# Kernel optimization log

Hardware: AMD Instinct MI355X
Metric: run time of the kernel (lower is better)

The kernel has to match this reference:

```python
"""Hybrid bidirectional encoder block (DEPTH layers) with parallel gated token mixers.

Per layer (pre-RMSNorm, plain residual adds):
  x <- x + 1/2 * SwiGLU_1(RMSNorm(x))                    (macaron half-step, before mixing)
  h  = RMSNorm(x)
  one combined input projection h @ w_in -> columns partitioned into
     [NA q | NA k | NA v | diff q(2 maps) | diff k(2 maps) | diff v | memory q]
  branch A: 2-D neighbourhood attention over the (ROWS x GRID_W) token grid,
            window min(8,ROWS) x 16 clamped inside the grid, learned per-head 2-D relative bias
  branch B: differential attention (two softmax maps, A1 - lambda*A2) with bidirectional ALiBi,
            per-head RMSNorm, scaled by (1 - lambda_init)
  branch C: cross-attention (4 heads) into 256 memory tokens (RMSNorm(mem) -> K/V)
  each branch projected to D_MODEL, merged by per-channel sigmoid gates from h, one output projection
  x <- x + W_out(sum_i g_i * y_i)
  x <- x + 1/2 * SwiGLU_2(RMSNorm(x))                    (macaron half-step, after mixing)
final RMSNorm.

Inputs: x (BATCH, SEQ, D_MODEL) f32, mem (BATCH, 256, D_MODEL) f32, per-layer weights stacked on a
leading DEPTH axis. Output: (BATCH, SEQ, D_MODEL).
"""
import math
import jax, jax.numpy as jnp
from jax import lax

D_MODEL = 1024
BATCH = 8
SEQ = 2048
DEPTH = 1

GRID_W = 64
NA_HEADS = 8
NA_HEAD_DIM = 64
NA_WIN_ROWS = 8
NA_WIN_COLS = 16
DIFF_HEADS = 4
DIFF_QK_DIM = 64
DIFF_V_DIM = 2 * DIFF_QK_DIM
Q_BLOCK = 128
MEM_TOKENS = 256
MEM_HEADS = 4
MEM_HEAD_DIM = 128
D_FF = 2816
N_BRANCH = 3
NORM_EPS = 1e-6

NA_WIDTH = NA_HEADS * NA_HEAD_DIM
DIFF_QK_WIDTH = DIFF_HEADS * 2 * DIFF_QK_DIM
DIFF_V_WIDTH = DIFF_HEADS * DIFF_V_DIM
MEM_WIDTH = MEM_HEADS * MEM_HEAD_DIM
IN_WIDTH = 3 * NA_WIDTH + 2 * DIFF_QK_WIDTH + DIFF_V_WIDTH + MEM_WIDTH


def rmsnorm(x, g):
    xf = x.astype(jnp.float32)
    y = xf * lax.rsqrt(jnp.mean(xf * xf, axis=-1, keepdims=True) + NORM_EPS)
    return (y * g.astype(jnp.float32)).astype(x.dtype)


def swiglu(x, w_gate, w_up, w_down):
    return (jax.nn.silu(x @ w_gate) * (x @ w_up)) @ w_down


def neighbourhood_attention(q, k, v, rpb):
    """q,k,v: (B,S,H,d); rpb: (H, 2*NA_WIN_ROWS-1, 2*NA_WIN_COLS-1). Returns (B,S,H*d)."""
    b, s, h, d = q.shape
    rows = s // GRID_W
    wr = min(NA_WIN_ROWS, rows)
    wc = min(NA_WIN_COLS, GRID_W)
    to_grid = lambda t: t.reshape(b, rows, GRID_W, h, d).transpose(0, 3, 1, 2, 4)
    qg, kg, vg = to_grid(q), to_grid(k), to_grid(v)
    cols = jnp.arange(GRID_W)
    col_start = jnp.clip(cols - wc // 2, 0, GRID_W - wc)
    col_idx = col_start[:, None] + jnp.arange(wc)[None, :]
    dc = col_idx - cols[:, None] + (NA_WIN_COLS - 1)
    row_ids = jnp.arange(rows)
    row_start = jnp.clip(row_ids - wr // 2, 0, rows - wr)
    scale = d ** -0.5

    def one_row(args):
        q_row, r, rs = args
        k_band = lax.dynamic_slice_in_dim(kg, rs, wr, axis=2)
        v_band = lax.dynamic_slice_in_dim(vg, rs, wr, axis=2)
        k_win = k_band[:, :, :, col_idx, :]
        v_win = v_band[:, :, :, col_idx, :]
        logits = jnp.einsum('bhqd,bhrqcd->bhqrc', q_row, k_win).astype(jnp.float32) * scale
        dr = rs + jnp.arange(wr) - r + (NA_WIN_ROWS - 1)
        bias = rpb[:, dr[None, :, None], dc[:, None, :]]
        logits = logits + bias.astype(jnp.float32)[None]
        p = jax.nn.softmax(logits.reshape(b, h, GRID_W, wr * wc), axis=-1)
        p = p.reshape(b, h, GRID_W, wr, wc).astype(v.dtype)
        return jnp.einsum('bhqrc,bhrqcd->bhqd', p, v_win)

    out = lax.map(one_row, (qg.transpose(2, 0, 1, 3, 4), row_ids, row_start))
    return out.transpose(1, 0, 3, 2, 4).reshape(b, s, h * d)


def differential_attention(q1, q2, k1, k2, v, lam, slopes):
    """q*,k*: (B,H,S,dk); v: (B,H,S,dv); lam scalar f32; slopes (H,). Returns (B,H,S,dv)."""
    b, h, s, dk = q1.shape
    dv = v.shape[-1]
    nb = s // Q_BLOCK
    scale = dk ** -0.5
    kpos = jnp.arange(s).astype(jnp.float32)

    def one_block(args):
        i, q1b, q2b = args
        qpos = (i * Q_BLOCK + jnp.arange(Q_BLOCK)).astype(jnp.float32)
        alibi = -slopes[:, None, None] * jnp.abs(qpos[:, None] - kpos[None, :])[None]
        p1 = jax.nn.softmax(jnp.einsum('bhqd,bhkd->bhqk', q1b, k1).astype(jnp.float32) * scale + alibi, axis=-1)
        p2 = jax.nn.softmax(jnp.einsum('bhqd,bhkd->bhqk', q2b, k2).astype(jnp.float32) * scale + alibi, axis=-1)
        w = (p1 - lam * p2).astype(v.dtype)
        return jnp.einsum('bhqk,bhkd->bhqd', w, v)

    blk = lambda t: t.reshape(b, h, nb, Q_BLOCK, dk).transpose(2, 0, 1, 3, 4)
    out = lax.map(one_block, (jnp.arange(nb), blk(q1), blk(q2)))
    return out.transpose(1, 2, 0, 3, 4).reshape(b, h, s, dv)


def memory_attention(q, k, v):
    """q: (B,S,H,d); k,v: (B,M,H,d). Returns (B,S,H*d)."""
    b, s, h, d = q.shape
    logits = jnp.einsum('bshd,bmhd->bhsm', q, k).astype(jnp.float32) * (d ** -0.5)
    p = jax.nn.softmax(logits, axis=-1).astype(v.dtype)
    return jnp.einsum('bhsm,bmhd->bshd', p, v).reshape(b, s, h * d)


def setup_inputs(seed: int = 0) -> dict:
    key = jax.random.key(seed)
    ks = jax.random.split(key, 32)
    f32 = jnp.float32
    nrm = lambda k, shape, scale: jax.random.normal(k, shape, f32) * scale
    gain = lambda k, shape: 1.0 + 0.05 * jax.random.normal(k, shape, f32)
    L, D = DEPTH, D_MODEL
    return {
        "x": jax.random.normal(ks[0], (BATCH, SEQ, D), f32),
        "mem": jax.random.normal(ks[1], (BATCH, MEM_TOKENS, D), f32),
        "ffn1_norm": gain(ks[2], (L, D)),
        "ffn1_w_gate": nrm(ks[3], (L, D, D_FF), D ** -0.5),
        "ffn1_w_up": nrm(ks[4], (L, D, D_FF), D ** -0.5),
        "ffn1_w_down": nrm(ks[5], (L, D_FF, D), D_FF ** -0.5),
        "mix_norm": gain(ks[6], (L, D)),
        "w_in": nrm(ks[7], (L, D, IN_WIDTH), D ** -0.5),
        "na_rpb": nrm(ks[8], (L, NA_HEADS, 2 * NA_WIN_ROWS - 1, 2 * NA_WIN_COLS - 1), 0.1),
        "diff_lambda_q1": nrm(ks[9], (L, DIFF_QK_DIM), 0.1),
        "diff_lambda_k1": nrm(ks[10], (L, DIFF_QK_DIM), 0.1),
        "diff_lambda_q2": nrm(ks[11], (L, DIFF_QK_DIM), 0.1),
        "diff_lambda_k2": nrm(ks[12], (L, DIFF_QK_DIM), 0.1),
        "diff_subln": gain(ks[13], (L, DIFF_V_DIM)),
        "mem_norm": gain(ks[14], (L, D)),
        "w_mem_kv": nrm(ks[15], (L, D, 2 * MEM_WIDTH), D ** -0.5),
        "w_gate": nrm(ks[16], (L, D, N_BRANCH * D), D ** -0.5),
        "b_gate": nrm(ks[17], (L, N_BRANCH * D), 0.01),
        "w_br_na": nrm(ks[18], (L, NA_WIDTH, D), NA_WIDTH ** -0.5),
        "w_br_diff": nrm(ks[19], (L, DIFF_V_WIDTH, D), DIFF_V_WIDTH ** -0.5),
        "w_br_mem": nrm(ks[20], (L, MEM_WIDTH, D), MEM_WIDTH ** -0.5),
        "w_out": nrm(ks[21], (L, D, D), D ** -0.5),
        "ffn2_norm": gain(ks[22], (L, D)),
        "ffn2_w_gate": nrm(ks[23], (L, D, D_FF), D ** -0.5),
        "ffn2_w_up": nrm(ks[24], (L, D, D_FF), D ** -0.5),
        "ffn2_w_down": nrm(ks[25], (L, D_FF, D), D_FF ** -0.5),
        "final_norm": gain(ks[26], (D,)),
    }


def reference(x, mem, ffn1_norm, ffn1_w_gate, ffn1_w_up, ffn1_w_down, mix_norm, w_in, na_rpb,
              diff_lambda_q1, diff_lambda_k1, diff_lambda_q2, diff_lambda_k2, diff_subln,
              mem_norm, w_mem_kv, w_gate, b_gate, w_br_na, w_br_diff, w_br_mem, w_out,
              ffn2_norm, ffn2_w_gate, ffn2_w_up, ffn2_w_down, final_norm):
    b, s, d_model = x.shape
    m = mem.shape[1]
    slopes = jnp.asarray([2.0 ** (-8.0 * (i + 1) / DIFF_HEADS) for i in range(DIFF_HEADS)], jnp.float32)
    o_nq = 0
    o_nk = o_nq + NA_WIDTH
    o_nv = o_nk + NA_WIDTH
    o_dq = o_nv + NA_WIDTH
    o_dk = o_dq + DIFF_QK_WIDTH
    o_dv = o_dk + DIFF_QK_WIDTH
    o_mq = o_dv + DIFF_V_WIDTH

    for l in range(DEPTH):
        x = x + 0.5 * swiglu(rmsnorm(x, ffn1_norm[l]), ffn1_w_gate[l], ffn1_w_up[l], ffn1_w_down[l])

        h = rmsnorm(x, mix_norm[l])
        proj = h @ w_in[l]

        na_shape = (b, s, NA_HEADS, NA_HEAD_DIM)
        na_q = proj[..., o_nq:o_nk].reshape(na_shape)
        na_k = proj[..., o_nk:o_nv].reshape(na_shape)
        na_v = proj[..., o_nv:o_dq].reshape(na_shape)
        y_na = neighbourhood_attention(na_q, na_k, na_v, na_rpb[l]) @ w_br_na[l]

        dq = proj[..., o_dq:o_dk].reshape(b, s, DIFF_HEADS, 2, DIFF_QK_DIM).transpose(3, 0, 2, 1, 4)
        dk = proj[..., o_dk:o_dv].reshape(b, s, DIFF_HEADS, 2, DIFF_QK_DIM).transpose(3, 0, 2, 1, 4)
        dv = proj[..., o_dv:o_mq].reshape(b, s, DIFF_HEADS, DIFF_V_DIM).transpose(0, 2, 1, 3)
        lam_init = 0.8 - 0.6 * math.exp(-0.3 * l)
        lam = (jnp.exp(jnp.sum(diff_lambda_q1[l].astype(jnp.float32) * diff_lambda_k1[l].astype(jnp.float32)))
               - jnp.exp(jnp.sum(diff_lambda_q2[l].astype(jnp.float32) * diff_lambda_k2[l].astype(jnp.float32)))
               + lam_init)
        o_diff = differential_attention(dq[0], dq[1], dk[0], dk[1], dv, lam, slopes)
        o_diff = rmsnorm(o_diff, diff_subln[l]) * (1.0 - lam_init)
        o_diff = o_diff.transpose(0, 2, 1, 3).reshape(b, s, DIFF_V_WIDTH)
        y_diff = o_diff @ w_br_diff[l]

        mq = proj[..., o_mq:].reshape(b, s, MEM_HEADS, MEM_HEAD_DIM)
        mkv = rmsnorm(mem, mem_norm[l]) @ w_mem_kv[l]
        mk = mkv[..., :MEM_WIDTH].reshape(b, m, MEM_HEADS, MEM_HEAD_DIM)
        mv = mkv[..., MEM_WIDTH:].reshape(b, m, MEM_HEADS, MEM_HEAD_DIM)
        y_mem = memory_attention(mq, mk, mv) @ w_br_mem[l]

        g = jax.nn.sigmoid((h @ w_gate[l] + b_gate[l]).astype(jnp.float32)).astype(h.dtype)
        g = g.reshape(b, s, N_BRANCH, d_model)
        merged = g[:, :, 0] * y_na + g[:, :, 1] * y_diff + g[:, :, 2] * y_mem
        x = x + merged @ w_out[l]

        x = x + 0.5 * swiglu(rmsnorm(x, ffn2_norm[l]), ffn2_w_gate[l], ffn2_w_up[l], ffn2_w_down[l])

    return rmsnorm(x, final_norm)
```

## Files before the change

kernel.hip:

```cpp
#include <hip/hip_runtime.h>
#include <hip/hip_cooperative_groups.h>
#include <cstdio>
#include <cstdint>
namespace cg = cooperative_groups;

#ifndef MK_N_LAUNCHES
#define MK_N_LAUNCHES 1
#endif

#ifndef PROBE_DUP
#define PROBE_DUP 0
#endif
#ifndef PROBE_SYNCS
#define PROBE_SYNCS 0
#endif
#define DUPF(k) (1 + ((PROBE_DUP >> (k)) & 1))

#define LAS __attribute__((address_space(3)))
#define DEV __device__ __forceinline__
typedef unsigned short bf16_t;
typedef short bf16x8 __attribute__((ext_vector_type(8)));
typedef short s16x4 __attribute__((ext_vector_type(4)));
typedef float f32x2 __attribute__((ext_vector_type(2)));
typedef float f32x4 __attribute__((ext_vector_type(4)));
// ... 284 lines not shown

DEV void transpose_item(const float* W, int K, int N, bf16_t* WT, int k0, int n0, int dst_row0, const float* gain, float cscale, LAS float* scr, int lane) {
    float wv[32];
#pragma unroll
    for (int i = 0; i < 32; ++i) wv[i] = __builtin_nontemporal_load(W + (size_t)(k0 + 2 * i + (lane >> 5)) * N + n0 + (lane & 31));
    const int c = lane & 7;
    f32x4 g0 = {cscale, cscale, cscale, cscale}, g1 = g0;
    if (gain) { g0 = *(const f32x4*)(gain + k0 + 8 * c) * cscale; g1 = *(const f32x4*)(gain + k0 + 8 * c + 4) * cscale; }
#pragma unroll
    for (int i = 0; i < 32; ++i) scr[(2 * i + (lane >> 5)) * 33 + (lane & 31)] = wv[i];
    asm volatile("s_waitcnt lgkmcnt(0)" ::: "memory");
#pragma unroll
    for (int j = 0; j < 4; ++j) { const int n = (lane >> 3) + 8 * j; const LAS float* s = scr + (8 * c) * 33 + n;
        u32x4 o; o.x = cvtpk(s[0 * 33] * g0[0], s[1 * 33] * g0[1]); o.y = cvtpk(s[2 * 33] * g0[2], s[3 * 33] * g0[3]); o.z = cvtpk(s[4 * 33] * g1[0], s[5 * 33] * g1[1]); o.w = cvtpk(s[6 * 33] * g1[2], s[7 * 33] * g1[3]);
        *(u32x4*)(WT + (size_t)(dst_row0 + n) * K + k0 + 8 * c) = o; }
    asm volatile("s_waitcnt lgkmcnt(0)" ::: "memory");
}
template <int MODE>
DEV void transpose_matrix(const float* W, int K, int N, bf16_t* WT, int row_off, const float* gain, LAS float* scr, int gw, int ngw, int lane) {
    const int nblk = N / 32, nitems = (K / 64) * nblk;
    for (int it0 = gw; it0 < DUPF(0) * nitems; it0 += ngw) {
        const int it = it0 >= nitems ? it0 - nitems : it0;
        const int kb = it / nblk, nb = it % nblk, n0 = 32 * nb;
        const int dr = MODE == 0 ? row_off + n0 : 256 * (n0 >> 7) + 128 * (MODE - 1) + (n0 & 127);
        transpose_item(W, K, N, WT, 64 * kb, n0, dr, gain, 1.0f, scr, lane);
    }
}
DEV void rowv_to_bf16(const f32x4 (&v)[4], bf16_t* orow, float* ssq_row, int lane) {
    float s = 0.f;
#pragma unroll
    for (int j = 0; j < 4; ++j) s += (v[j][0] * v[j][0] + v[j][1] * v[j][1]) + (v[j][2] * v[j][2] + v[j][3] * v[j][3]);
    s = wave_sum(s);
    u32x2* o8 = (u32x2*)orow + lane;
#pragma unroll
    for (int j = 0; j < 4; ++j) { u32x2 w; w.x = cvtpk(v[j][0], v[j][1]); w.y = cvtpk(v[j][2], v[j][3]); o8[64 * j] = w; }
    if (lane < 16) ssq_row[lane] = lane == 0 ? s : 0.f;
}

#define MFMA32(a, b, c) __builtin_amdgcn_mfma_f32_32x32x16_bf16((a), (b), (c), 0, 0, 0)
typedef short v4i16_t __attribute__((ext_vector_type(4)));
DEV s16x4 vtr(const LAS char* p) { return __builtin_bit_cast(s16x4, __builtin_amdgcn_ds_read_tr16_b64_v4i16((LAS v4i16_t*)p)); }
DEV int crow(int r, int hi) { return (r & 3) + 8 * (r >> 2) + 4 * hi; }
constexpr float NEG_BIG = -3.0e38f;

constexpr int ALDS_V = 0, ALDS_K = 36864, ALDS_X = 70656;
static_assert(ALDS_X + 65536 <= 131072 + 8192, "attention LDS");

template <int NCH> DEV void tile_gload(u32x4 (&st)[NCH / 8], const char* g, size_t gp, int tid) {
#pragma unroll
    for (int i = 0; i < NCH / 8; ++i) { const int c = tid + NTHR * i, row = c / NCH, ch = c % NCH; st[i] = *(const u32x4*)(g + (size_t)row * gp + ch * 16); }
}
template <int NCH, int PITCH> DEV void tile_swrite(const u32x4 (&st)[NCH / 8], LAS char* l, int tid) {
#pragma unroll
    for (int i = 0; i < NCH / 8; ++i) { const int c = tid + NTHR * i, row = c / NCH, ch = c % NCH; *(LAS u32x4*)(l + row * PITCH + ch * 16) = st[i]; }
}
template <int DK, int KP> DEV void qk_tile(f32x16& p0, f32x16& p1, const LAS char* Kt, const bf16x8 (&qf)[DK / 16], int r32, int hi) {
    const LAS char* ka = Kt + r32 * KP + hi * 16;
#pragma unroll
    for (int r = 0; r < 16; ++r) { p0[r] = 0.f; p1[r] = 0.f; }
#pragma unroll
    for (int ks = 0; ks < DK / 16; ++ks) {
        const bf16x8 a0 = *(const LAS bf16x8*)(ka + ks * 32), a1 = *(const LAS bf16x8*)(ka + 32 * KP + ks * 32);
        p0 = MFMA32(a0, qf[ks], p0); p1 = MFMA32(a1, qf[ks], p1);
    }
}
template <int DV, int VP> DEV void softmax_pv(f32x16& p0, f32x16& p1, f32x16 (&o)[DV / 32], float& m, float& l, const LAS char* Vt, int lane) {
    float mx = fmaxf(p0[0], p1[0]);
#pragma unroll
    for (int r = 1; r < 16; ++r) mx = fmaxf(mx, fmaxf(p0[r], p1[r]));
    mx = fmaxf(mx, __shfl_xor(mx, 32));
    const float mnew = fmaxf(m, mx), alpha = __builtin_amdgcn_exp2f(m - mnew);
    m = mnew; float s = 0.f;
#pragma unroll
    for (int r = 0; r < 16; ++r) { p0[r] = __builtin_amdgcn_exp2f(p0[r] - mnew); p1[r] = __builtin_amdgcn_exp2f(p1[r] - mnew); s += p0[r] + p1[r]; }
    l = l * alpha + s;
    if (__any(alpha != 1.0f)) {
#pragma unroll
        for (int d = 0; d < DV / 32; ++d)
#pragma unroll
            for (int r = 0; r < 16; ++r) o[d][r] *= alpha;
    }
    const int hi = lane >> 5;
    const LAS char* va = Vt + (4 * hi + ((lane & 15) >> 2)) * VP + (16 * ((lane >> 4) & 1) + 4 * (lane & 3)) * 2;
#pragma unroll
    for (int s4 = 0; s4 < 4; ++s4) {
        u32x4 pw;
        if (s4 == 0) { pw.x = cvtpk(p0[0], p0[1]); pw.y = cvtpk(p0[2], p0[3]); pw.z = cvtpk(p0[4], p0[5]); pw.w = cvtpk(p0[6], p0[7]); }
        else if (s4 == 1) { pw.x = cvtpk(p0[8], p0[9]); pw.y = cvtpk(p0[10], p0[11]); pw.z = cvtpk(p0[12], p0[13]); pw.w = cvtpk(p0[14], p0[15]); }
        else if (s4 == 2) { pw.x = cvtpk(p1[0], p1[1]); pw.y = cvtpk(p1[2], p1[3]); pw.z = cvtpk(p1[4], p1[5]); pw.w = cvtpk(p1[6], p1[7]); }
        else { pw.x = cvtpk(p1[8], p1[9]); pw.y = cvtpk(p1[10], p1[11]); pw.z = cvtpk(p1[12], p1[13]); pw.w = cvtpk(p1[14], p1[15]); }
        const bf16x8 pf = __builtin_bit_cast(bf16x8, pw);
#pragma unroll
        for (int d = 0; d < DV / 32; ++d) {
            const s16x4 lo = vtr(va + (16 * s4) * VP + d * 64), hh = vtr(va + (16 * s4 + 8) * VP + d * 64);
            const bf16x8 vf = __builtin_shufflevector(lo, hh, 0, 1, 2, 3, 4, 5, 6, 7);
            o[d] = MFMA32(vf, pf, o[d]);
        }
    }
}
template <int DV> DEV void store_ot(const f32x16 (&o)[DV / 32], float inv, bf16_t* orow, int hi) {
#pragma unroll
    for (int d = 0; d < DV / 32; ++d)
#pragma unroll
        for (int g = 0; g < 4; ++g) { u32x2 w; w.x = cvtpk(o[d][4 * g] * inv, o[d][4 * g + 1] * inv); w.y = cvtpk(o[d][4 * g + 2] * inv, o[d][4 * g + 3] * inv);
            *(u32x2*)(orow + 32 * d + 8 * g + 4 * hi) = w; }
}

struct AttnArgs { const bf16_t* proj; const bf16_t* mkv; bf16_t* att; const float* rpb; const float* lq1; const float* lk1; const float* lq2; const float* lk2; const float* subln; };

DEV void diff_unit(const AttnArgs& A, LAS char* lds, int b, int h, int qb, float lam) {
    constexpr int KP = 272, VP = 320, NT = SEQ / 64;
    const int tid = threadIdx.x, lane = tid & 63, r32 = lane & 31, hi = lane >> 5, wid = __builtin_amdgcn_readfirstlane(tid >> 6), map = wid >> 2;
    const size_t rowb = (size_t)b * SEQ; const int q0 = qb * 128 + (wid & 3) * 32;
    const bf16_t* qp = A.proj + (rowb + q0 + r32) * INW + O_DQ + h * 128 + map * 64 + hi * 8;
    bf16x8 qf[4];
#pragma unroll
    for (int ks = 0; ks < 4; ++ks) qf[ks] = *(const bf16x8*)(qp + ks * 16);
    const char* kg = (const char*)(A.proj + rowb * INW + O_DK + h * 128); const char* vg = (const char*)(A.proj + rowb * INW + O_DV + h * 128);
    const size_t gp = (size_t)INW * 2;
    f32x16 o[4];
#pragma unroll
    for (int d = 0; d < 4; ++d)
#pragma unroll
        for (int r = 0; r < 16; ++r) o[d][r] = 0.f;
    float m = -1.0e30f, l = 0.f;
    const float c2 = 0.125f * LOG2E, sl2 = exp2f(-2.0f * (float)(h + 1)) * LOG2E;
    const float qpos = (float)(q0 + r32 - 4 * hi);
    u32x4 ks_[2], vs_[2];
    tile_gload<16>(ks_, kg, gp, tid); tile_gload<16>(vs_, vg, gp, tid);
    for (int t = 0; t < NT; ++t) {
        __syncthreads();
        tile_swrite<16, KP>(ks_, lds + ALDS_K, tid); tile_swrite<16, VP>(vs_, lds + ALDS_V, tid);
        __syncthreads();
        if (t + 1 < NT) { tile_gload<16>(ks_, kg + (size_t)(t + 1) * 64 * gp, gp, tid); tile_gload<16>(vs_, vg + (size_t)(t + 1) * 64 * gp, gp, tid); }
        f32x16 p0, p1;
        qk_tile<64, KP>(p0, p1, lds + ALDS_K + map * 128, qf, r32, hi);
        const float dq = qpos - (float)(t * 64);
#pragma unroll
        for (int r = 0; r < 16; ++r) { const float kr = (float)((r & 3) + 8 * (r >> 2));
            p0[r] = p0[r] * c2 - sl2 * fabsf(dq - kr); p1[r] = p1[r] * c2 - sl2 * fabsf(dq - (kr + 32.f)); }
        softmax_pv<128, VP>(p0, p1, o, m, l, lds + ALDS_V, lane);
    }
    l += __shfl_xor(l, 32);
    const float inv = (map ? lam : 1.0f) / l;
    LAS f32x4* xch = (LAS f32x4*)(lds + ALDS_X + (wid & 3) * 16384) + lane;
    if (map) {
#pragma unroll
        for (int d = 0; d < 4; ++d)
#pragma unroll
            for (int g = 0; g < 4; ++g) xch[(d * 4 + g) * 64] = (f32x4){o[d][4 * g] * inv, o[d][4 * g + 1] * inv, o[d][4 * g + 2] * inv, o[d][4 * g + 3] * inv};
    }
    __syncthreads();
    if (!map) {
        float ss = 0.f;
#pragma unroll
        for (int d = 0; d < 4; ++d)
#pragma unroll
            for (int g = 0; g < 4; ++g) { const f32x4 x2 = xch[(d * 4 + g) * 64];
#pragma unroll
                for (int i = 0; i < 4; ++i) { const float v = o[d][4 * g + i] * inv - x2[i]; o[d][4 * g + i] = v; ss += v * v; } }
        ss += __shfl_xor(ss, 32);
        const float rn = __builtin_amdgcn_rsqf(ss * (1.0f / 128.0f) + EPS) * 0.8f;
        bf16_t* orow = A.att + (rowb + q0 + r32) * ATTW + 512 + h * 128;
#pragma unroll
        for (int d = 0; d < 4; ++d)
#pragma unroll
            for (int g = 0; g < 4; ++g) { const f32x4 sg = *(const f32x4*)(A.subln + 32 * d + 8 * g + 4 * hi); u32x2 w;
                w.x = cvtpk(o[d][4 * g] * rn * sg[0], o[d][4 * g + 1] * rn * sg[1]); w.y = cvtpk(o[d][4 * g + 2] * rn * sg[2], o[d][4 * g + 3] * rn * sg[3]);
                *(u32x2*)(orow + 32 * d + 8 * g + 4 * hi) = w; }
    }
}
DEV void na_unit(const AttnArgs& A, LAS char* lds, int b, int r, int hg) {
    constexpr int KP = 528, VP = 576;
    const int tid = threadIdx.x, lane = tid & 63, r32 = lane & 31, hi = lane >> 5, wid = __builtin_amdgcn_readfirstlane(tid >> 6), hh = wid >> 1, head = hg * 4 + hh;
    const size_t rowb = (size_t)b * SEQ; const int c = (wid & 1) * 32 + r32;
    const bf16_t* qp = A.proj + (rowb + r * 64 + c) * INW + O_NQ + head * 64 + hi * 8;
    bf16x8 qf[4];
#pragma unroll
    for (int ks = 0; ks < 4; ++ks) qf[ks] = *(const bf16x8*)(qp + ks * 16);
    const int rs = min(max(r - 4, 0), 24), cs = min(max(c - 8, 0), 48);
    const char* kg = (const char*)(A.proj + (rowb + rs * 64) * INW + O_NK + hg * 256); const char* vg = (const char*)(A.proj + (rowb + rs * 64) * INW + O_NV + hg * 256);
    const size_t gp = (size_t)INW * 2;
    const LAS float* tab = (const LAS float*)(lds + ALDS_X) + head * 465;
    f32x16 o[2];
#pragma unroll
    for (int d = 0; d < 2; ++d)
#pragma unroll
        for (int rr = 0; rr < 16; ++rr) o[d][rr] = 0.f;
    float m = -1.0e30f, l = 0.f; const float c2 = 0.125f * LOG2E;
    u32x4 ks_[4], vs_[4];
    tile_gload<32>(ks_, kg, gp, tid); tile_gload<32>(vs_, vg, gp, tid);
    for (int j = 0; j < 8; ++j) {
        __syncthreads();
        tile_swrite<32, KP>(ks_, lds + ALDS_K, tid); tile_swrite<32, VP>(vs_, lds + ALDS_V, tid);
        __syncthreads();
        if (j + 1 < 8) { tile_gload<32>(ks_, kg + (size_t)(j + 1) * 64 * gp, gp, tid); tile_gload<32>(vs_, vg + (size_t)(j + 1) * 64 * gp, gp, tid); }
        f32x16 p0, p1;
        qk_tile<64, KP>(p0, p1, lds + ALDS_K + hh * 128, qf, r32, hi);
        const int dr = rs + j - r + 7; const LAS float* trow = tab + dr * 31 + 15 - c;
#pragma unroll
        for (int rr = 0; rr < 16; ++rr) {
            const int kc0 = crow(rr, hi), kc1 = kc0 + 32;
            const bool v0 = (unsigned)(kc0 - cs) < 16u, v1 = (unsigned)(kc1 - cs) < 16u;
            const float b0 = trow[v0 ? kc0 : c], b1 = trow[v1 ? kc1 : c];
            p0[rr] = v0 ? p0[rr] * c2 + b0 : NEG_BIG; p1[rr] = v1 ? p1[rr] * c2 + b1 : NEG_BIG;
        }
        softmax_pv<64, VP>(p0, p1, o, m, l, lds + ALDS_V + hh * 128, lane);
    }
    l += __shfl_xor(l, 32);
    store_ot<64>(o, 1.0f / l, A.att + (rowb + r * 64 + c) * ATTW + head * 64, hi);
}
DEV void mem_unit(const AttnArgs& A, LAS char* lds, int b, int h, int qb) {
    constexpr int KP = 272, VP = 320;
    const int tid = threadIdx.x, lane = tid & 63, r32 = lane & 31, hi = lane >> 5, wid = __builtin_amdgcn_readfirstlane(tid >> 6);
    const size_t row = (size_t)b * SEQ + qb * 256 + wid * 32 + r32;
    const bf16_t* qp = A.proj + row * INW + O_MQ + h * 128 + hi * 8;
    bf16x8 qf[8];
#pragma unroll
    for (int ks = 0; ks < 8; ++ks) qf[ks] = *(const bf16x8*)(qp + ks * 16);
    const char* kg = (const char*)(A.mkv + (size_t)b * MEMT * 1024 + h * 128); const char* vg = kg + 512 * 2;
    const size_t gp = 1024 * 2;
    f32x16 o[4];
#pragma unroll
    for (int d = 0; d < 4; ++d)
#pragma unroll
        for (int rr = 0; rr < 16; ++rr) o[d][rr] = 0.f;
    float m = -1.0e30f, l = 0.f; const float c2 = 0.08838834764831845f * LOG2E;
    u32x4 ks_[2], vs_[2];
    tile_gload<16>(ks_, kg, gp, tid); tile_gload<16>(vs_, vg, gp, tid);
    for (int t = 0; t < 4; ++t) {
        __syncthreads();
        tile_swrite<16, KP>(ks_, lds + ALDS_K, tid); tile_swrite<16, VP>(vs_, lds + ALDS_V, tid);
        __syncthreads();
        if (t + 1 < 4) { tile_gload<16>(ks_, kg + (size_t)(t + 1) * 64 * gp, gp, tid); tile_gload<16>(vs_, vg + (size_t)(t + 1) * 64 * gp, gp, tid); }
        f32x16 p0, p1;
        qk_tile<128, KP>(p0, p1, lds + ALDS_K, qf, r32, hi);
#pragma unroll
        for (int rr = 0; rr < 16; ++rr) { p0[rr] *= c2; p1[rr] *= c2; }
        softmax_pv<128, VP>(p0, p1, o, m, l, lds + ALDS_V, lane);
    }
    l += __shfl_xor(l, 32);
    store_ot<128>(o, 1.0f / l, A.att + row * ATTW + 1024 + h * 128, hi);
}
DEV void attention_phase(const AttnArgs& A, LAS char* lds, int c, int G, int dup) {
    const int lane = threadIdx.x & 63;
    const float lam = __expf(wave_sum(A.lq1[lane] * A.lk1[lane])) - __expf(wave_sum(A.lq2[lane] * A.lk2[lane])) + 0.2f;
    for (int uu = c; uu < dup * NB * 4 * 16; uu += G) { const int u = uu & 511; diff_unit(A, lds, u >> 6, (u >> 4) & 3, u & 15, lam); }
    __syncthreads();
    for (int i = threadIdx.x; i < 8 * 15 * 31; i += NTHR) ((LAS float*)(lds + ALDS_X))[i] = A.rpb[i] * LOG2E;
    for (int uu = c; uu < dup * NB * 32 * 2; uu += G) { const int u = uu & 511; na_unit(A, lds, u >> 6, (u >> 1) & 31, u & 1); }
    for (int uu = c; uu < dup * NB * 4 * 8; uu += G) { const int u = uu & 255; mem_unit(A, lds, u >> 5, (u >> 3) & 3, u & 7); }
}


#define XB_TMO      128
#define XB_XCNT(j)  (256  + 64 * (j))
#define XB_XSUB(j)  (1280 + 64 * (j))
#define XB_XGEN(j)  (2304 + 64 * (j))
#define XB_TOP      3328
#define XB_TOPGEN   3392
#define XCD_BAR_WORDS 3456
#define XB_SPIN_CAP (1u << 18)

__device__ __forceinline__ unsigned xb_ld(unsigned* p)              { return __hip_atomic_load(p, __ATOMIC_RELAXED, __HIP_MEMORY_SCOPE_AGENT); }
__device__ __forceinline__ unsigned xb_add(unsigned* p, unsigned v) { return __hip_atomic_fetch_add(p, v, __ATOMIC_RELAXED, __HIP_MEMORY_SCOPE_AGENT); }
__device__ __forceinline__ unsigned xb_xcc_id() { return (unsigned)__builtin_amdgcn_s_getreg((3 << 11) | 20) & 0xFu; }
#define XB_SPIN(cond, bar) do { unsigned _sp = 0; while (cond) { __builtin_amdgcn_s_sleep(1); \
    if ((++_sp & 255u) == 0u) { if (xb_ld(&(bar)[XB_TMO])) break; if (_sp > XB_SPIN_CAP) { atomicAdd(&(bar)[XB_TMO], 1u); break; } } } } while (0)

struct XcdBarrier {
    unsigned* bar; unsigned x;
    volatile LAS unsigned* st;
};

__device__ __forceinline__ XcdBarrier xcd_barrier_post(unsigned* bar, volatile LAS unsigned* st) {
    XcdBarrier b; b.bar = bar; b.x = xb_xcc_id(); b.st = st;
// ... 55 lines not shown
    unsigned char* ws = a.ws;
    const float *x = a.in[0], *mem = a.in[1], *ffn1_norm = a.in[2], *ffn1_wg = a.in[3], *ffn1_wu = a.in[4], *ffn1_wd = a.in[5], *mix_norm = a.in[6], *w_in = a.in[7], *na_rpb = a.in[8],
                *lq1 = a.in[9], *lk1 = a.in[10], *lq2 = a.in[11], *lk2 = a.in[12], *subln = a.in[13], *mem_norm = a.in[14], *w_mem_kv = a.in[15], *w_gate = a.in[16], *b_gate = a.in[17],
                *w_br_na = a.in[18], *w_br_diff = a.in[19], *w_br_mem = a.in[20], *w_out = a.in[21], *ffn2_norm = a.in[22], *ffn2_wg = a.in[23], *ffn2_wu = a.in[24], *ffn2_wd = a.in[25], *final_norm = a.in[26];
    bf16_t *W1T = (bf16_t*)(ws + WS_W1T), *WD1T = (bf16_t*)(ws + WS_WD1T), *WMIX = (bf16_t*)(ws + WS_WMIX), *WBR = (bf16_t*)(ws + WS_WBR), *WOUT = (bf16_t*)(ws + WS_WOUT),
           *W2T = (bf16_t*)(ws + WS_W2T), *WD2T = (bf16_t*)(ws + WS_WD2T), *XB = (bf16_t*)(ws + WS_XB), *MKV = (bf16_t*)(ws + WS_MKV), *HID = (bf16_t*)(ws + WS_HID),
           *PROJ = (bf16_t*)(ws + WS_PROJ), *GATES = (bf16_t*)(ws + WS_GATES), *ATT = (bf16_t*)(ws + WS_ATT), *X2B = (bf16_t*)(ws + WS_X2B);
    float* SSQ = (float*)(ws + WS_SSQ); float* out = a.out;
    const int lo = a.ph_lo, hi = a.ph_hi;
    volatile LAS unsigned* bst = (volatile LAS unsigned*)(lds + LDS_MISC);
    if (tid < 16) bst[tid] = 0u;
    __syncthreads();
    XcdBarrier bar; bar.bar = (unsigned*)(ws + WS_CTL); bar.x = 0; bar.st = bst;
    if (a.coop) bar = xcd_barrier_post((unsigned*)(ws + WS_CTL), bst);
    if (a.coop == 2) grid.sync();
#define IN(k) (lo <= (k) && (k) < hi)
#define SEAM(k) do { if (IN(k) && IN((k) + 1)) { if (a.coop) xcd_barrier(bar); } } while (0)

    if (IN(0)) {
        LAS float* scr = (LAS float*)(lds + wave * 16384);
        const int gw = c * NWAVES + wave, ngw = G * NWAVES;
        transpose_matrix<1>(ffn1_wg, D, FF, W1T, 0, ffn1_norm, scr, gw, ngw, lane);
        transpose_matrix<2>(ffn1_wu, D, FF, W1T, 0, ffn1_norm, scr, gw, ngw, lane);
        transpose_matrix<0>(ffn1_wd, FF, D, WD1T, 0, nullptr, scr, gw, ngw, lane);
        transpose_matrix<0>(w_in, D, INW, WMIX, 0, mix_norm, scr, gw, ngw, lane);
        transpose_matrix<0>(w_gate, D, GW, WMIX, INW, mix_norm, scr, gw, ngw, lane);
        transpose_matrix<0>(w_mem_kv, D, 1024, WMIX, INW + GW, mem_norm, scr, gw, ngw, lane);
        transpose_matrix<0>(w_br_na, 512, D, WBR, 0, nullptr, scr, gw, ngw, lane);
        transpose_matrix<0>(w_br_diff, 512, D, WBR, D, nullptr, scr, gw, ngw, lane);
        transpose_matrix<0>(w_br_mem, 512, D, WBR, 2 * D, nullptr, scr, gw, ngw, lane);
        transpose_matrix<0>(w_out, D, D, WOUT, 0, nullptr, scr, gw, ngw, lane);
        transpose_matrix<1>(ffn2_wg, D, FF, W2T, 0, ffn2_norm, scr, gw, ngw, lane);
        transpose_matrix<2>(ffn2_wu, D, FF, W2T, 0, ffn2_norm, scr, gw, ngw, lane);
        transpose_matrix<0>(ffn2_wd, FF, D, WD2T, 0, nullptr, scr, gw, ngw, lane);
        for (int r0 = gw; r0 < DUPF(0) * (M + MEMR); r0 += 2 * ngw) {
            const int rA = r0 >= M + MEMR ? r0 - (M + MEMR) : r0, r1 = r0 + ngw; const bool two = r1 < DUPF(0) * (M + MEMR); const int rB = r1 >= M + MEMR ? r1 - (M + MEMR) : r1;
            const float* pA = rA < M ? x + (size_t)rA * D : mem + (size_t)(rA - M) * D; const float* pB = rB < M ? x + (size_t)rB * D : mem + (size_t)(rB - M) * D;
            f32x4 va[4], vb[4];
#pragma unroll
            for (int j = 0; j < 4; ++j) va[j] = ((const f32x4*)pA)[lane + 64 * j];
            if (two) {
#pragma unroll
                for (int j = 0; j < 4; ++j) vb[j] = ((const f32x4*)pB)[lane + 64 * j];
            }
            rowv_to_bf16(va, XB + (size_t)rA * D, SSQ + (size_t)rA * 16, lane);
            if (two) rowv_to_bf16(vb, XB + (size_t)rB * D, SSQ + (size_t)rB * 16, lane);
        }
    }
    SEAM(0);
    if (IN(1)) {
        pg8::SchedRect S; S.so.init(M, 2 * FF); S.A = (const char*)XB; S.B = (const char*)W1T; S.at = (size_t)256 * D * 2; S.bt = (size_t)256 * D * 2; S.G = G; S.c = c; S.dup = DUPF(1);
        pg8::EpiSwiglu E{HID, SSQ};
        pg8::gemm_phase(lds, D, D, D, S, E);
    }
    SEAM(1);
    if (IN(2)) {
        pg8::SchedRect S; S.so.init(M, D); S.A = (const char*)HID; S.B = (const char*)WD1T; S.at = (size_t)256 * FF * 2; S.bt = (size_t)256 * FF * 2; S.G = G; S.c = c; S.dup = DUPF(2);
        pg8::EpiResid E{x, out, XB, SSQ, 0.5f};
        pg8::gemm_phase(lds, FF, FF, FF, S, E);
    }
    SEAM(2);
    if (IN(3)) {
        pg8::SchedP3 S; S.so.init(M, INW); S.A = (const char*)XB; S.B = (const char*)WMIX; S.at = (size_t)256 * D * 2; S.bt = (size_t)256 * D * 2; S.G = G; S.c = c; S.dup = DUPF(3);
        pg8::EpiProj E{PROJ, MKV, SSQ};
        pg8::gemm_phase(lds, D, D, D, S, E);
    }
    SEAM(3);
    if (IN(4)) {
        const AttnArgs A{PROJ, MKV, ATT, na_rpb, lq1, lk1, lq2, lk2, subln};
        attention_phase(A, (LAS char*)lds, c, G, DUPF(4));
    }
    SEAM(4);
    if (IN(5)) {
        pg8::SchedRect S; S.so.init(M, GW); S.A = (const char*)XB; S.B = (const char*)(WMIX + (size_t)INW * D); S.at = (size_t)256 * D * 2; S.bt = (size_t)256 * D * 2; S.G = G; S.c = c; S.dup = DUPF(5);
        pg8::EpiGate E{GATES, SSQ, b_gate};
        pg8::gemm_phase(lds, D, D, D, S, E);
    }
    SEAM(5);
    if (IN(6)) {
        pg8::SchedBr S; S.so.init(M, D); S.A = (const char*)ATT; S.B = (const char*)WBR; S.at = (size_t)256 * ATTW * 2; S.bt = (size_t)256 * 512 * 2; S.G = G; S.c = c; S.dup = DUPF(6);
        pg8::EpiMerge E{XB, GATES};
        pg8::gemm_phase(lds, 512, ATTW, 512, S, E);
    }
    SEAM(6);
    if (IN(7)) {
        pg8::SchedRect S; S.so.init(M, D); S.A = (const char*)XB; S.B = (const char*)WOUT; S.at = (size_t)256 * D * 2; S.bt = (size_t)256 * D * 2; S.G = G; S.c = c; S.dup = 1;
        pg8::EpiResid E{out, out, X2B, SSQ, 1.0f};
        pg8::gemm_phase(lds, D, D, D, S, E);
// ... 56 lines not shown
```

Before: 1.263 ms.

## Overlap weight transposes with GEMM tails, double-buffer attention tiles, lazy softmax rescale

Most weight-transpose work moves out of the prologue into the idle tail blocks of the first FFN and projection GEMM phases. The softmax scale factors are folded into the transposed w_in columns, so the attention kernels no longer multiply scores by them. Attention K/V tiles are double-buffered in LDS, which drops one barrier per tile, and V fragment reads are prefetched ahead of the MFMAs. Softmax now uses a thresholded lazy max update with permlane32 swaps. Differential attention visits key tiles starting from the diagonal and precomputes the ALiBi bias for off-diagonal tiles, and attention work units are remapped across blocks. The lazy rescale risks overflow if scores grow well past the threshold, and the schedule depends on G==256 tail arithmetic.

```diff
diff --git a/kernel.hip b/kernel.hip
--- a/kernel.hip
+++ b/kernel.hip
@@ -330,8 +330,9 @@
     for (int it0 = gw; it0 < DUPF(0) * nitems; it0 += ngw) {
         const int it = it0 >= nitems ? it0 - nitems : it0;
         const int kb = it / nblk, nb = it % nblk, n0 = 32 * nb;
-        const int dr = MODE == 0 ? row_off + n0 : 256 * (n0 >> 7) + 128 * (MODE - 1) + (n0 & 127);
-        transpose_item(W, K, N, WT, 64 * kb, n0, dr, gain, 1.0f, scr, lane);
+        const int dr = (MODE == 0 || MODE == 3) ? row_off + n0 : 256 * (n0 >> 7) + 128 * (MODE - 1) + (n0 & 127);
+        const float cs = MODE != 3 ? 1.0f : (n0 < O_NK || (n0 >= O_DQ && n0 < O_DK)) ? 0.125f * LOG2E : n0 >= O_MQ ? 0.08838834764831845f * LOG2E : 1.0f;
+        transpose_item(W, K, N, WT, 64 * kb, n0, dr, gain, cs, scr, lane);
     }
 }
 DEV void rowv_to_bf16(const f32x4 (&v)[4], bf16_t* orow, float* ssq_row, int lane) {
@@ -349,7 +350,7 @@
 typedef short v4i16_t __attribute__((ext_vector_type(4)));
 DEV s16x4 vtr(const LAS char* p) { return __builtin_bit_cast(s16x4, __builtin_amdgcn_ds_read_tr16_b64_v4i16((LAS v4i16_t*)p)); }
 DEV int crow(int r, int hi) { return (r & 3) + 8 * (r >> 2) + 4 * hi; }
-constexpr float NEG_BIG = -3.0e38f;
+constexpr float NEG_BIG = -3.0e38f, SM_THR = 8.0f;
 
 constexpr int ALDS_V = 0, ALDS_K = 36864, ALDS_X = 70656;
 static_assert(ALDS_X + 65536 <= 131072 + 8192, "attention LDS");
@@ -364,32 +365,39 @@
 }
 template <int DK, int KP> DEV void qk_tile(f32x16& p0, f32x16& p1, const LAS char* Kt, const bf16x8 (&qf)[DK / 16], int r32, int hi) {
     const LAS char* ka = Kt + r32 * KP + hi * 16;
-#pragma unroll
-    for (int r = 0; r < 16; ++r) { p0[r] = 0.f; p1[r] = 0.f; }
 #pragma unroll
     for (int ks = 0; ks < DK / 16; ++ks) {
         const bf16x8 a0 = *(const LAS bf16x8*)(ka + ks * 32), a1 = *(const LAS bf16x8*)(ka + 32 * KP + ks * 32);
         p0 = MFMA32(a0, qf[ks], p0); p1 = MFMA32(a1, qf[ks], p1);
     }
 }
-template <int DV, int VP> DEV void softmax_pv(f32x16& p0, f32x16& p1, f32x16 (&o)[DV / 32], float& m, float& l, const LAS char* Vt, int lane) {
-    float mx = fmaxf(p0[0], p1[0]);
-#pragma unroll
-    for (int r = 1; r < 16; ++r) mx = fmaxf(mx, fmaxf(p0[r], p1[r]));
-    mx = fmaxf(mx, __shfl_xor(mx, 32));
-    const float mnew = fmaxf(m, mx), alpha = __builtin_amdgcn_exp2f(m - mnew);
-    m = mnew; float s = 0.f;
-#pragma unroll
-    for (int r = 0; r < 16; ++r) { p0[r] = __builtin_amdgcn_exp2f(p0[r] - mnew); p1[r] = __builtin_amdgcn_exp2f(p1[r] - mnew); s += p0[r] + p1[r]; }
-    l = l * alpha + s;
-    if (__any(alpha != 1.0f)) {
-#pragma unroll
-        for (int d = 0; d < DV / 32; ++d)
-#pragma unroll
-            for (int r = 0; r < 16; ++r) o[d][r] *= alpha;
-    }
+DEV float xhalf_max(float v) { auto rr = __builtin_amdgcn_permlane32_swap(__float_as_uint(v), __float_as_uint(v), false, false); return fmaxf(__uint_as_float(rr[0]), __uint_as_float(rr[1])); }
+DEV float xhalf_sum(float v) { auto rr = __builtin_amdgcn_permlane32_swap(__float_as_uint(v), __float_as_uint(v), false, false); return __uint_as_float(rr[0]) + __uint_as_float(rr[1]); }
+template <int DV, int VP> DEV void softmax_pv(f32x16& p0, f32x16& p1, f32x16 (&o)[DV / 32], float& mref, float& l, bool first, const LAS char* Vt, int lane) {
+    constexpr int ND = DV / 32;
     const int hi = lane >> 5;
     const LAS char* va = Vt + (4 * hi + ((lane & 15) >> 2)) * VP + (16 * ((lane >> 4) & 1) + 4 * (lane & 3)) * 2;
+    s16x4 vlo[ND], vhi[ND];
+#pragma unroll
+    for (int d = 0; d < ND; ++d) { vlo[d] = vtr(va + d * 64); vhi[d] = vtr(va + 8 * VP + d * 64); }
+    float mx = fmaxf(p0[0], p1[0]);
+#pragma unroll
+    for (int r = 1; r < 16; ++r) mx = fmaxf(mx, fmaxf(p0[r], p1[r]));
+    mx = xhalf_max(mx);
+    if (first || __any(mx > SM_THR)) {
+        const float delta = first ? mx : fmaxf(mx, 0.f);
+        mref += delta; const float sc = first ? 1.0f : __builtin_amdgcn_exp2f(-delta); l *= sc;
+#pragma unroll
+        for (int r = 0; r < 16; ++r) { p0[r] -= delta; p1[r] -= delta; }
+#pragma unroll
+        for (int d = 0; d < ND; ++d)
+#pragma unroll
+            for (int r = 0; r < 16; ++r) o[d][r] *= sc;
+    }
+    float s = 0.f;
+#pragma unroll
+    for (int r = 0; r < 16; ++r) { p0[r] = __builtin_amdgcn_exp2f(p0[r]); p1[r] = __builtin_amdgcn_exp2f(p1[r]); s += p0[r] + p1[r]; }
+    l += s;
 #pragma unroll
     for (int s4 = 0; s4 < 4; ++s4) {
         u32x4 pw;
@@ -398,12 +406,15 @@
         else if (s4 == 2) { pw.x = cvtpk(p1[0], p1[1]); pw.y = cvtpk(p1[2], p1[3]); pw.z = cvtpk(p1[4], p1[5]); pw.w = cvtpk(p1[6], p1[7]); }
         else { pw.x = cvtpk(p1[8], p1[9]); pw.y = cvtpk(p1[10], p1[11]); pw.z = cvtpk(p1[12], p1[13]); pw.w = cvtpk(p1[14], p1[15]); }
         const bf16x8 pf = __builtin_bit_cast(bf16x8, pw);
-#pragma unroll
-        for (int d = 0; d < DV / 32; ++d) {
-            const s16x4 lo = vtr(va + (16 * s4) * VP + d * 64), hh = vtr(va + (16 * s4 + 8) * VP + d * 64);
-            const bf16x8 vf = __builtin_shufflevector(lo, hh, 0, 1, 2, 3, 4, 5, 6, 7);
-            o[d] = MFMA32(vf, pf, o[d]);
-        }
+        bf16x8 vf[ND];
+#pragma unroll
+        for (int d = 0; d < ND; ++d) vf[d] = __builtin_shufflevector(vlo[d], vhi[d], 0, 1, 2, 3, 4, 5, 6, 7);
+        if (s4 < 3) {
+#pragma unroll
+            for (int d = 0; d < ND; ++d) { vlo[d] = vtr(va + (16 * (s4 + 1)) * VP + d * 64); vhi[d] = vtr(va + (16 * (s4 + 1) + 8) * VP + d * 64); }
+        }
+#pragma unroll
+        for (int d = 0; d < ND; ++d) o[d] = MFMA32(vf[d], pf, o[d]);
     }
 }
 template <int DV> DEV void store_ot(const f32x16 (&o)[DV / 32], float inv, bf16_t* orow, int hi) {
@@ -417,7 +428,7 @@
 struct AttnArgs { const bf16_t* proj; const bf16_t* mkv; bf16_t* att; const float* rpb; const float* lq1; const float* lk1; const float* lq2; const float* lk2; const float* subln; };
 
 DEV void diff_unit(const AttnArgs& A, LAS char* lds, int b, int h, int qb, float lam) {
-    constexpr int KP = 272, VP = 320, NT = SEQ / 64;
+    constexpr int KP = 272, VP = 320, NT = SEQ / 64, BUFB = 64 * KP + 64 * VP, VOFF = 64 * KP;
     const int tid = threadIdx.x, lane = tid & 63, r32 = lane & 31, hi = lane >> 5, wid = __builtin_amdgcn_readfirstlane(tid >> 6), map = wid >> 2;
     const size_t rowb = (size_t)b * SEQ; const int q0 = qb * 128 + (wid & 3) * 32;
     const bf16_t* qp = A.proj + (rowb + q0 + r32) * INW + O_DQ + h * 128 + map * 64 + hi * 8;
@@ -425,33 +436,56 @@
 #pragma unroll
     for (int ks = 0; ks < 4; ++ks) qf[ks] = *(const bf16x8*)(qp + ks * 16);
     const char* kg = (const char*)(A.proj + rowb * INW + O_DK + h * 128); const char* vg = (const char*)(A.proj + rowb * INW + O_DV + h * 128);
-    const size_t gp = (size_t)INW * 2;
+    const size_t gp = (size_t)INW * 2, tp = 64 * gp;
     f32x16 o[4];
 #pragma unroll
     for (int d = 0; d < 4; ++d)
 #pragma unroll
         for (int r = 0; r < 16; ++r) o[d][r] = 0.f;
-    float m = -1.0e30f, l = 0.f;
-    const float c2 = 0.125f * LOG2E, sl2 = exp2f(-2.0f * (float)(h + 1)) * LOG2E;
-    const float qpos = (float)(q0 + r32 - 4 * hi);
+    float mref = 0.f, l = 0.f;
+    const float sl2 = exp2f(-2.0f * (float)(h + 1)) * LOG2E;
+    const float qpos = (float)(q0 + r32), qh = qpos - (float)(4 * hi);
+    float Bv[16];
+#pragma unroll
+    for (int r = 0; r < 16; ++r) Bv[r] = sl2 * (float)crow(r, hi);
+    int nl = 2 * qb - 1, nr = 2 * qb + 1; bool right = true;
+#define NEXT_TILE(T) do { if ((right && nr < NT) || nl < 0) { T = nr++; } else { T = nl--; } right = !right; } while (0)
     u32x4 ks_[2], vs_[2];
-    tile_gload<16>(ks_, kg, gp, tid); tile_gload<16>(vs_, vg, gp, tid);
-    for (int t = 0; t < NT; ++t) {
+    int t_cur = 2 * qb, t_nxt, t_n2 = 0;
+    tile_gload<16>(ks_, kg + (size_t)t_cur * tp, gp, tid); tile_gload<16>(vs_, vg + (size_t)t_cur * tp, gp, tid);
+    tile_swrite<16, KP>(ks_, lds, tid); tile_swrite<16, VP>(vs_, lds + VOFF, tid);
+    NEXT_TILE(t_nxt);
+    tile_gload<16>(ks_, kg + (size_t)t_nxt * tp, gp, tid); tile_gload<16>(vs_, vg + (size_t)t_nxt * tp, gp, tid);
+    for (int i = 0; i < NT; ++i) {
+        LAS char* cb = lds + (i & 1) * BUFB; LAS char* nb = lds + ((i + 1) & 1) * BUFB;
         __syncthreads();
-        tile_swrite<16, KP>(ks_, lds + ALDS_K, tid); tile_swrite<16, VP>(vs_, lds + ALDS_V, tid);
-        __syncthreads();
-        if (t + 1 < NT) { tile_gload<16>(ks_, kg + (size_t)(t + 1) * 64 * gp, gp, tid); tile_gload<16>(vs_, vg + (size_t)(t + 1) * 64 * gp, gp, tid); }
+        if (i + 1 < NT) { tile_swrite<16, KP>(ks_, nb, tid); tile_swrite<16, VP>(vs_, nb + VOFF, tid); }
+        if (i + 2 < NT) { NEXT_TILE(t_n2); tile_gload<16>(ks_, kg + (size_t)t_n2 * tp, gp, tid); tile_gload<16>(vs_, vg + (size_t)t_n2 * tp, gp, tid); }
+        const int k0 = t_cur * 64; const bool diag = (k0 <= q0 + 31) && (k0 + 63 >= q0);
         f32x16 p0, p1;
-        qk_tile<64, KP>(p0, p1, lds + ALDS_K + map * 128, qf, r32, hi);
-        const float dq = qpos - (float)(t * 64);
-#pragma unroll
-        for (int r = 0; r < 16; ++r) { const float kr = (float)((r & 3) + 8 * (r >> 2));
-            p0[r] = p0[r] * c2 - sl2 * fabsf(dq - kr); p1[r] = p1[r] * c2 - sl2 * fabsf(dq - (kr + 32.f)); }
-        softmax_pv<128, VP>(p0, p1, o, m, l, lds + ALDS_V, lane);
-    }
-    l += __shfl_xor(l, 32);
+        if (diag) {
+#pragma unroll
+            for (int r = 0; r < 16; ++r) { p0[r] = -mref; p1[r] = -mref; }
+        } else {
+            const float sg = k0 < q0 ? 1.0f : -1.0f, w0 = sg * sl2 * ((float)k0 - qpos) - mref, w1 = w0 + sg * 32.0f * sl2;
+#pragma unroll
+            for (int r = 0; r < 16; ++r) { p0[r] = fmaf(sg, Bv[r], w0); p1[r] = fmaf(sg, Bv[r], w1); }
+        }
+        qk_tile<64, KP>(p0, p1, cb + map * 128, qf, r32, hi);
+        if (diag) {
+            const float dq = qh - (float)k0;
+#pragma unroll
+            for (int r = 0; r < 16; ++r) { const float kr = (float)((r & 3) + 8 * (r >> 2));
+                p0[r] -= sl2 * fabsf(dq - kr); p1[r] -= sl2 * fabsf(dq - (kr + 32.f)); }
+        }
+        softmax_pv<128, VP>(p0, p1, o, mref, l, i == 0, cb + VOFF, lane);
+        t_cur = t_nxt; t_nxt = t_n2;
+    }
+#undef NEXT_TILE
+    l = xhalf_sum(l);
     const float inv = (map ? lam : 1.0f) / l;
-    LAS f32x4* xch = (LAS f32x4*)(lds + ALDS_X + (wid & 3) * 16384) + lane;
+    __syncthreads();
+    LAS f32x4* xch = (LAS f32x4*)(lds + (wid & 3) * 16384) + lane;
     if (map) {
 #pragma unroll
         for (int d = 0; d < 4; ++d)
@@ -467,7 +501,7 @@
             for (int g = 0; g < 4; ++g) { const f32x4 x2 = xch[(d * 4 + g) * 64];
 #pragma unroll
                 for (int i = 0; i < 4; ++i) { const float v = o[d][4 * g + i] * inv - x2[i]; o[d][4 * g + i] = v; ss += v * v; } }
-        ss += __shfl_xor(ss, 32);
+        ss = xhalf_sum(ss);
         const float rn = __builtin_amdgcn_rsqf(ss * (1.0f / 128.0f) + EPS) * 0.8f;
         bf16_t* orow = A.att + (rowb + q0 + r32) * ATTW + 512 + h * 128;
 #pragma unroll
@@ -477,6 +511,7 @@
                 w.x = cvtpk(o[d][4 * g] * rn * sg[0], o[d][4 * g + 1] * rn * sg[1]); w.y = cvtpk(o[d][4 * g + 2] * rn * sg[2], o[d][4 * g + 3] * rn * sg[3]);
                 *(u32x2*)(orow + 32 * d + 8 * g + 4 * hi) = w; }
     }
+    __syncthreads();
 }
 DEV void na_unit(const AttnArgs& A, LAS char* lds, int b, int r, int hg) {
     constexpr int KP = 528, VP = 576;
@@ -495,7 +530,7 @@
     for (int d = 0; d < 2; ++d)
 #pragma unroll
         for (int rr = 0; rr < 16; ++rr) o[d][rr] = 0.f;
-    float m = -1.0e30f, l = 0.f; const float c2 = 0.125f * LOG2E;
+    float mref = 0.f, l = 0.f;
     u32x4 ks_[4], vs_[4];
     tile_gload<32>(ks_, kg, gp, tid); tile_gload<32>(vs_, vg, gp, tid);
     for (int j = 0; j < 8; ++j) {
@@ -504,6 +539,8 @@
         __syncthreads();
         if (j + 1 < 8) { tile_gload<32>(ks_, kg + (size_t)(j + 1) * 64 * gp, gp, tid); tile_gload<32>(vs_, vg + (size_t)(j + 1) * 64 * gp, gp, tid); }
         f32x16 p0, p1;
+#pragma unroll
+        for (int rr = 0; rr < 16; ++rr) { p0[rr] = -mref; p1[rr] = -mref; }
         qk_tile<64, KP>(p0, p1, lds + ALDS_K + hh * 128, qf, r32, hi);
         const int dr = rs + j - r + 7; const LAS float* trow = tab + dr * 31 + 15 - c;
 #pragma unroll
@@ -511,15 +548,15 @@
             const int kc0 = crow(rr, hi), kc1 = kc0 + 32;
             const bool v0 = (unsigned)(kc0 - cs) < 16u, v1 = (unsigned)(kc1 - cs) < 16u;
             const float b0 = trow[v0 ? kc0 : c], b1 = trow[v1 ? kc1 : c];
-            p0[rr] = v0 ? p0[rr] * c2 + b0 : NEG_BIG; p1[rr] = v1 ? p1[rr] * c2 + b1 : NEG_BIG;
-        }
-        softmax_pv<64, VP>(p0, p1, o, m, l, lds + ALDS_V + hh * 128, lane);
-    }
-    l += __shfl_xor(l, 32);
+            p0[rr] = v0 ? p0[rr] + b0 : NEG_BIG; p1[rr] = v1 ? p1[rr] + b1 : NEG_BIG;
+        }
+        softmax_pv<64, VP>(p0, p1, o, mref, l, j == 0, lds + ALDS_V + hh * 128, lane);
+    }
+    l = xhalf_sum(l);
     store_ot<64>(o, 1.0f / l, A.att + (rowb + r * 64 + c) * ATTW + head * 64, hi);
 }
 DEV void mem_unit(const AttnArgs& A, LAS char* lds, int b, int h, int qb) {
-    constexpr int KP = 272, VP = 320;
+    constexpr int KP = 272, VP = 320, NT = 4, BUFB = 64 * KP + 64 * VP, VOFF = 64 * KP;
     const int tid = threadIdx.x, lane = tid & 63, r32 = lane & 31, hi = lane >> 5, wid = __builtin_amdgcn_readfirstlane(tid >> 6);
     const size_t row = (size_t)b * SEQ + qb * 256 + wid * 32 + r32;
     const bf16_t* qp = A.proj + row * INW + O_MQ + h * 128 + hi * 8;
@@ -527,39 +564,42 @@
 #pragma unroll
     for (int ks = 0; ks < 8; ++ks) qf[ks] = *(const bf16x8*)(qp + ks * 16);
     const char* kg = (const char*)(A.mkv + (size_t)b * MEMT * 1024 + h * 128); const char* vg = kg + 512 * 2;
-    const size_t gp = 1024 * 2;
+    const size_t gp = 1024 * 2, tp = 64 * gp;
     f32x16 o[4];
 #pragma unroll
     for (int d = 0; d < 4; ++d)
 #pragma unroll
         for (int rr = 0; rr < 16; ++rr) o[d][rr] = 0.f;
-    float m = -1.0e30f, l = 0.f; const float c2 = 0.08838834764831845f * LOG2E;
+    float mref = 0.f, l = 0.f;
     u32x4 ks_[2], vs_[2];
     tile_gload<16>(ks_, kg, gp, tid); tile_gload<16>(vs_, vg, gp, tid);
-    for (int t = 0; t < 4; ++t) {
+    __syncthreads();
+    tile_swrite<16, KP>(ks_, lds, tid); tile_swrite<16, VP>(vs_, lds + VOFF, tid);
+    tile_gload<16>(ks_, kg + tp, gp, tid); tile_gload<16>(vs_, vg + tp, gp, tid);
+    for (int t = 0; t < NT; ++t) {
+        LAS char* cb = lds + (t & 1) * BUFB; LAS char* nb = lds + ((t + 1) & 1) * BUFB;
         __syncthreads();
-        tile_swrite<16, KP>(ks_, lds + ALDS_K, tid); tile_swrite<16, VP>(vs_, lds + ALDS_V, tid);
-        __syncthreads();
-        if (t + 1 < 4) { tile_gload<16>(ks_, kg + (size_t)(t + 1) * 64 * gp, gp, tid); tile_gload<16>(vs_, vg + (size_t)(t + 1) * 64 * gp, gp, tid); }
+        if (t + 1 < NT) { tile_swrite<16, KP>(ks_, nb, tid); tile_swrite<16, VP>(vs_, nb + VOFF, tid); }
+        if (t + 2 < NT) { tile_gload<16>(ks_, kg + (size_t)(t + 2) * tp, gp, tid); tile_gload<16>(vs_, vg + (size_t)(t + 2) * tp, gp, tid); }
         f32x16 p0, p1;
-        qk_tile<128, KP>(p0, p1, lds + ALDS_K, qf, r32, hi);
-#pragma unroll
-        for (int rr = 0; rr < 16; ++rr) { p0[rr] *= c2; p1[rr] *= c2; }
-        softmax_pv<128, VP>(p0, p1, o, m, l, lds + ALDS_V, lane);
-    }
-    l += __shfl_xor(l, 32);
+#pragma unroll
+        for (int rr = 0; rr < 16; ++rr) { p0[rr] = -mref; p1[rr] = -mref; }
+        qk_tile<128, KP>(p0, p1, cb, qf, r32, hi);
+        softmax_pv<128, VP>(p0, p1, o, mref, l, t == 0, cb + VOFF, lane);
+    }
+    l = xhalf_sum(l);
     store_ot<128>(o, 1.0f / l, A.att + row * ATTW + 1024 + h * 128, hi);
 }
-DEV void attention_phase(const AttnArgs& A, LAS char* lds, int c, int G, int dup) {
+DEV void attention_phase(const AttnArgs& A, LAS char* lds, int c0, int G, int dup) {
     const int lane = threadIdx.x & 63;
+    const int c = (G % 8 == 0) ? (c0 % 8) * (G / 8) + c0 / 8 : c0;
     const float lam = __expf(wave_sum(A.lq1[lane] * A.lk1[lane])) - __expf(wave_sum(A.lq2[lane] * A.lk2[lane])) + 0.2f;
-    for (int uu = c; uu < dup * NB * 4 * 16; uu += G) { const int u = uu & 511; diff_unit(A, lds, u >> 6, (u >> 4) & 3, u & 15, lam); }
+    for (int uu = c; uu < dup * DUPF(11) * NB * 4 * 16; uu += G) { const int u = uu & 511; diff_unit(A, lds, u >> 6, (u >> 4) & 3, u & 15, lam); }
     __syncthreads();
     for (int i = threadIdx.x; i < 8 * 15 * 31; i += NTHR) ((LAS float*)(lds + ALDS_X))[i] = A.rpb[i] * LOG2E;
-    for (int uu = c; uu < dup * NB * 32 * 2; uu += G) { const int u = uu & 511; na_unit(A, lds, u >> 6, (u >> 1) & 31, u & 1); }
-    for (int uu = c; uu < dup * NB * 4 * 8; uu += G) { const int u = uu & 255; mem_unit(A, lds, u >> 5, (u >> 3) & 3, u & 7); }
-}
-
+    for (int uu = c; uu < dup * DUPF(12) * NB * 32 * 2; uu += G) { const int u = uu & 511; na_unit(A, lds, u >> 6, (u >> 1) & 31, u & 1); }
+    for (int uu = c; uu < dup * DUPF(13) * NB * 4 * 8; uu += G) { const int u = uu & 255; mem_unit(A, lds, u >> 5, (u >> 3) & 3, u & 7); }
+}
 
 #define XB_TMO      128
 #define XB_XCNT(j)  (256  + 64 * (j))
@@ -661,17 +701,6 @@
         const int gw = c * NWAVES + wave, ngw = G * NWAVES;
         transpose_matrix<1>(ffn1_wg, D, FF, W1T, 0, ffn1_norm, scr, gw, ngw, lane);
         transpose_matrix<2>(ffn1_wu, D, FF, W1T, 0, ffn1_norm, scr, gw, ngw, lane);
-        transpose_matrix<0>(ffn1_wd, FF, D, WD1T, 0, nullptr, scr, gw, ngw, lane);
-        transpose_matrix<0>(w_in, D, INW, WMIX, 0, mix_norm, scr, gw, ngw, lane);
-        transpose_matrix<0>(w_gate, D, GW, WMIX, INW, mix_norm, scr, gw, ngw, lane);
-        transpose_matrix<0>(w_mem_kv, D, 1024, WMIX, INW + GW, mem_norm, scr, gw, ngw, lane);
-        transpose_matrix<0>(w_br_na, 512, D, WBR, 0, nullptr, scr, gw, ngw, lane);
-        transpose_matrix<0>(w_br_diff, 512, D, WBR, D, nullptr, scr, gw, ngw, lane);
-        transpose_matrix<0>(w_br_mem, 512, D, WBR, 2 * D, nullptr, scr, gw, ngw, lane);
-        transpose_matrix<0>(w_out, D, D, WOUT, 0, nullptr, scr, gw, ngw, lane);
-        transpose_matrix<1>(ffn2_wg, D, FF, W2T, 0, ffn2_norm, scr, gw, ngw, lane);
-        transpose_matrix<2>(ffn2_wu, D, FF, W2T, 0, ffn2_norm, scr, gw, ngw, lane);
-        transpose_matrix<0>(ffn2_wd, FF, D, WD2T, 0, nullptr, scr, gw, ngw, lane);
         for (int r0 = gw; r0 < DUPF(0) * (M + MEMR); r0 += 2 * ngw) {
             const int rA = r0 >= M + MEMR ? r0 - (M + MEMR) : r0, r1 = r0 + ngw; const bool two = r1 < DUPF(0) * (M + MEMR); const int rB = r1 >= M + MEMR ? r1 - (M + MEMR) : r1;
             const float* pA = rA < M ? x + (size_t)rA * D : mem + (size_t)(rA - M) * D; const float* pB = rB < M ? x + (size_t)rB * D : mem + (size_t)(rB - M) * D;
@@ -691,6 +720,20 @@
         pg8::SchedRect S; S.so.init(M, 2 * FF); S.A = (const char*)XB; S.B = (const char*)W1T; S.at = (size_t)256 * D * 2; S.bt = (size_t)256 * D * 2; S.G = G; S.c = c; S.dup = DUPF(1);
         pg8::EpiSwiglu E{HID, SSQ};
         pg8::gemm_phase(lds, D, D, D, S, E);
+        constexpr int NFULL = ((M / 256) * (2 * FF / 256)) % 256;
+        if (G == 256 && c >= NFULL) {
+            LAS float* scr = (LAS float*)(lds + wave * 16384); const int gw = (c - NFULL) * NWAVES + wave, ngw = (G - NFULL) * NWAVES;
+            transpose_matrix<0>(ffn1_wd, FF, D, WD1T, 0, nullptr, scr, gw, ngw, lane);
+            transpose_matrix<3>(w_in, D, INW, WMIX, 0, mix_norm, scr, gw, ngw, lane);
+            transpose_matrix<0>(w_mem_kv, D, 1024, WMIX, INW + GW, mem_norm, scr, gw, ngw, lane);
+            transpose_matrix<0>(w_gate, D, GW, WMIX, INW, mix_norm, scr, gw, ngw, lane);
+        } else if (G != 256) {
+            LAS float* scr = (LAS float*)(lds + wave * 16384); const int gw = c * NWAVES + wave, ngw = G * NWAVES;
+            transpose_matrix<0>(ffn1_wd, FF, D, WD1T, 0, nullptr, scr, gw, ngw, lane);
+            transpose_matrix<3>(w_in, D, INW, WMIX, 0, mix_norm, scr, gw, ngw, lane);
+            transpose_matrix<0>(w_mem_kv, D, 1024, WMIX, INW + GW, mem_norm, scr, gw, ngw, lane);
+            transpose_matrix<0>(w_gate, D, GW, WMIX, INW, mix_norm, scr, gw, ngw, lane);
+        }
     }
     SEAM(1);
     if (IN(2)) {
@@ -703,6 +746,19 @@
         pg8::SchedP3 S; S.so.init(M, INW); S.A = (const char*)XB; S.B = (const char*)WMIX; S.at = (size_t)256 * D * 2; S.bt = (size_t)256 * D * 2; S.G = G; S.c = c; S.dup = DUPF(3);
         pg8::EpiProj E{PROJ, MKV, SSQ};
         pg8::gemm_phase(lds, D, D, D, S, E);
+        constexpr int NFULL = ((M / 256) * (INW / 256) + 32) % 256;
+        {
+            const bool part = (G == 256); if (!part || c >= NFULL) {
+            LAS float* scr = (LAS float*)(lds + wave * 16384); const int gw = (part ? c - NFULL : c) * NWAVES + wave, ngw = (part ? G - NFULL : G) * NWAVES;
+            transpose_matrix<0>(w_br_na, 512, D, WBR, 0, nullptr, scr, gw, ngw, lane);
+            transpose_matrix<0>(w_br_diff, 512, D, WBR, D, nullptr, scr, gw, ngw, lane);
+            transpose_matrix<0>(w_br_mem, 512, D, WBR, 2 * D, nullptr, scr, gw, ngw, lane);
+            transpose_matrix<0>(w_out, D, D, WOUT, 0, nullptr, scr, gw, ngw, lane);
+            transpose_matrix<1>(ffn2_wg, D, FF, W2T, 0, ffn2_norm, scr, gw, ngw, lane);
+            transpose_matrix<2>(ffn2_wu, D, FF, W2T, 0, ffn2_norm, scr, gw, ngw, lane);
+            transpose_matrix<0>(ffn2_wd, FF, D, WD2T, 0, nullptr, scr, gw, ngw, lane);
+            }
+        }
     }
     SEAM(3);
     if (IN(4)) {
```

Measured after the change: 1.182 ms. 1.07x faster.
